# Performance work log

Hardware: AMD Instinct MI355X
Metric: run time of the kernel (lower is better)

Reference implementation:

```python
import math
import jax, jax.numpy as jnp
from jax import lax
import numpy as np

D_MODEL = 2048
BATCH = 16
SEQ = 2048
DEPTH = 2

MIX_WIDTH = D_MODEL
HEAD_DIM = 128
SSM_WIDTH = MIX_WIDTH // 4
SSM_GROUP = 16
SSM_GROUPS = SSM_WIDTH // SSM_GROUP
SSM_STATE = 64
ATTN_HEADS = (MIX_WIDTH // 2) // HEAD_DIM
ATTN_KV_HEADS = ATTN_HEADS // 4
ATTN_WIDTH = ATTN_HEADS * HEAD_DIM
KV_WIDTH = ATTN_KV_HEADS * HEAD_DIM
WINDOW = 128
BLOCK = 128
NB_SIDE = -(-WINDOW // BLOCK)
ROPE_THETA = 500000.0
ROPE_DIMS = HEAD_DIM // 4
RET_WIDTH = MIX_WIDTH - SSM_WIDTH - ATTN_WIDTH
RET_HEADS = RET_WIDTH // HEAD_DIM
RET_CHUNK = 128
RET_THETA = 10000.0
EPS = 1e-6

_IN_SIZES = (SSM_WIDTH, SSM_WIDTH,
             ATTN_WIDTH, KV_WIDTH, KV_WIDTH, ATTN_WIDTH,
             RET_WIDTH, RET_WIDTH, RET_WIDTH, RET_WIDTH)
IN_WIDTH = sum(_IN_SIZES)
_IN_SPLITS = tuple(int(s) for s in np.cumsum(_IN_SIZES)[:-1])


def rms_norm(x, w):
    xf = x.astype(jnp.float32)
    y = xf * lax.rsqrt(jnp.mean(xf * xf, axis=-1, keepdims=True) + EPS)
    return (y * w.astype(jnp.float32)).astype(x.dtype)


def rotary(x, positions, n_rot, theta):
    half = n_rot // 2
    inv = theta ** (-jnp.arange(half, dtype=jnp.float32) * 2.0 / n_rot)
    ang = positions.astype(jnp.float32)[..., None] * inv
    cos = jnp.cos(ang)[:, :, None, :]
    sin = jnp.sin(ang)[:, :, None, :]
    x1 = x[..., :half].astype(jnp.float32)
    x2 = x[..., half:n_rot].astype(jnp.float32)
    rot = jnp.concatenate([x1 * cos - x2 * sin, x2 * cos + x1 * sin], axis=-1).astype(x.dtype)
    return jnp.concatenate([rot, x[..., n_rot:]], axis=-1)


def _complex_affine_combine(e1, e2):
    a1r, a1i, b1r, b1i = e1
    a2r, a2i, b2r, b2i = e2
    return (a2r * a1r - a2i * a1i,
            a2r * a1i + a2i * a1r,
            a2r * b1r - a2i * b1i + b2r,
            a2r * b1i + a2i * b1r + b2i)


def s5_direction(u, lam_re, lam_im, log_dt, b_re, b_im, c_re, c_im, reverse):
    Bn, L, G, P = u.shape
    N = lam_re.shape[-1]
    f32 = jnp.float32
    dt = jnp.exp(log_dt.astype(f32))[:, None]
    lr = lam_re.astype(f32)
    li = lam_im.astype(f32)
    mag = jnp.exp(lr * dt)
    ang = li * dt
    ab_re = mag * jnp.cos(ang)
    ab_im = mag * jnp.sin(ang)
    nr = ab_re - 1.0
    den = lr * lr + li * li
    f_re = (nr * lr + ab_im * li) / den
    f_im = (ab_im * lr - nr * li) / den
    br = b_re.astype(f32)
    bi = b_im.astype(f32)
    bb_re = f_re[..., None] * br - f_im[..., None] * bi
    bb_im = f_re[..., None] * bi + f_im[..., None] * br
    uf = u.astype(f32)
    bu_re = jnp.einsum('blgp,gnp->blgn', uf, bb_re)
    bu_im = jnp.einsum('blgp,gnp->blgn', uf, bb_im)
    a_re = jnp.broadcast_to(ab_re, (1, L, G, N))
    a_im = jnp.broadcast_to(ab_im, (1, L, G, N))
    _, _, h_re, h_im = lax.associative_scan(
        _complex_affine_combine, (a_re, a_im, bu_re, bu_im), reverse=reverse, axis=1)
    return (jnp.einsum('blgn,gpn->blgp', h_re, c_re.astype(f32))
            - jnp.einsum('blgn,gpn->blgp', h_im, c_im.astype(f32)))


def window_attention(q, k, v, sink):
    Bn, L, H, Dh = q.shape
    Hk = k.shape[2]
    rep = H // Hk
    nb = L // BLOCK
    kw = (2 * NB_SIDE + 1) * BLOCK
    qb = q.reshape(Bn, nb, BLOCK, Hk, rep, Dh)
    pad = ((0, 0), (NB_SIDE * BLOCK, NB_SIDE * BLOCK), (0, 0), (0, 0))
    kp = jnp.pad(k, pad)
    vp = jnp.pad(v, pad)
    kb = jnp.concatenate([kp[:, i * BLOCK:i * BLOCK + L].reshape(Bn, nb, BLOCK, Hk, Dh)
                          for i in range(2 * NB_SIDE + 1)], axis=2)
    vb = jnp.concatenate([vp[:, i * BLOCK:i * BLOCK + L].reshape(Bn, nb, BLOCK, Hk, Dh)
                          for i in range(2 * NB_SIDE + 1)], axis=2)
    qi = jnp.arange(BLOCK)[:, None]
    kj = jnp.arange(kw)[None, :]
    rel = kj - NB_SIDE * BLOCK - qi
    kpos = jnp.arange(nb)[:, None, None] * BLOCK + kj[None] - NB_SIDE * BLOCK
    mask = (jnp.abs(rel)[None] <= WINDOW) & (kpos >= 0) & (kpos < L)
    s = jnp.einsum('bcqgrd,bckgd->bgrcqk', qb, kb).astype(jnp.float32) * (Dh ** -0.5)
    s = jnp.where(mask, s, -1e30)
    sk = sink.astype(jnp.float32).reshape(Hk, rep)[None, :, :, None, None, None]
    m = jnp.maximum(jnp.max(s, axis=-1, keepdims=True), sk)
    p = jnp.exp(s - m)
    p = p / (jnp.sum(p, axis=-1, keepdims=True) + jnp.exp(sk - m))
    o = jnp.einsum('bgrcqk,bckgd->bcqgrd', p.astype(v.dtype), vb)
    return o.reshape(Bn, L, H, Dh)


def bidirectional_retention(q, k, v):
    Bn, L, H, Dh = q.shape
    C = RET_CHUNK
    nc = L // C
    f32 = jnp.float32
    lg = jnp.log1p(-jnp.exp2(-5.0 - jnp.arange(H, dtype=f32)))
    qc = (q * (Dh ** -0.5)).reshape(Bn, nc, C, H, Dh)
    kc = (k * (Dh ** -0.5)).reshape(Bn, nc, C, H, Dh)
    vc = v.reshape(Bn, nc, C, H, Dh)
    idx = jnp.arange(C, dtype=f32)
    dec = jnp.exp(jnp.abs(idx[:, None] - idx[None, :])[None] * lg[:, None, None])
    sc = jnp.einsum('bnihd,bnjhd->bnhij', qc, kc) * dec
    o = jnp.einsum('bnhij,bnjhd->bnihd', sc, vc)
    w_to_end = jnp.exp((C - 1.0 - idx)[:, None] * lg[None, :])
    w_from_start = jnp.exp(idx[:, None] * lg[None, :])
    kv_fwd = jnp.einsum('bnjhd,jh,bnjhe->nbhde', kc, w_to_end, vc)
    kv_bwd = jnp.einsum('bnjhd,jh,bnjhe->nbhde', kc, w_from_start, vc)
    g_chunk = jnp.exp(C * lg)[None, :, None, None]

    def step(state, kv):
        return g_chunk * state + kv, state

    init = jnp.zeros((Bn, H, Dh, Dh), kv_fwd.dtype)
    _, s_past = lax.scan(step, init, kv_fwd)
    _, s_fut = lax.scan(step, init, kv_bwd, reverse=True)
    past_w = jnp.exp((idx + 1.0)[:, None] * lg[None, :])[:, :, None]
    fut_w = jnp.exp((C - idx)[:, None] * lg[None, :])[:, :, None]
    o = (o + jnp.einsum('bnihd,nbhde->bnihe', qc, s_past) * past_w
         + jnp.einsum('bnihd,nbhde->bnihe', qc, s_fut) * fut_w)
    return o.reshape(Bn, L, H, Dh)


def head_group_norm(o, w):
    Bn, L, H, Dh = o.shape
    of = o.astype(jnp.float32)
    mu = jnp.mean(of, axis=-1, keepdims=True)
    var = jnp.mean(jnp.square(of - mu), axis=-1, keepdims=True)
    y = ((of - mu) * lax.rsqrt(var + EPS)).reshape(Bn, L, H * Dh)
    return y * w.astype(jnp.float32)


def setup_inputs(seed: int = 0) -> dict:
    key = jax.random.key(seed)
    ks = jax.random.split(key, 24)
    f32 = jnp.float32
    G, P, N = SSM_GROUPS, SSM_GROUP, SSM_STATE

    def nrm(k, shape, s):
        return s * jax.random.normal(k, shape, f32)

    x = nrm(ks[0], (BATCH, SEQ, D_MODEL), 1.0)
    c = nrm(ks[1], (BATCH, D_MODEL), 1.0)
    offset = jax.random.randint(ks[2], (BATCH, 1), 0, 1024, dtype=jnp.int32)
    positions = offset + jnp.arange(SEQ, dtype=jnp.int32)[None, :]
    norm_w = 1.0 + nrm(ks[3], (DEPTH, D_MODEL), 0.02)
    ada_w = nrm(ks[4], (DEPTH, D_MODEL, 3 * D_MODEL), 0.5 * D_MODEL ** -0.5)
    ada_b = nrm(ks[5], (DEPTH, 3 * D_MODEL), 0.02)
    w_in = nrm(ks[6], (DEPTH, D_MODEL, IN_WIDTH), D_MODEL ** -0.5)
    w_out = nrm(ks[7], (DEPTH, MIX_WIDTH, D_MODEL), MIX_WIDTH ** -0.5)
    n_idx = jnp.arange(N, dtype=f32)
    ssm_lam_re = -0.5 + nrm(ks[8], (DEPTH, 2, G, N), 0.01)
    ssm_lam_im = jnp.pi * n_idx + nrm(ks[9], (DEPTH, 2, G, N), 0.01)
    ssm_log_dt = jax.random.uniform(ks[10], (DEPTH, 2, G), f32, math.log(1e-3), math.log(1e-1))
    ssm_b_re = nrm(ks[11], (DEPTH, 2, G, N, P), (2 * P) ** -0.5)
    ssm_b_im = nrm(ks[12], (DEPTH, 2, G, N, P), (2 * P) ** -0.5)
    ssm_c_re = nrm(ks[13], (DEPTH, 2, G, P, N), 0.5)
    ssm_c_im = nrm(ks[14], (DEPTH, 2, G, P, N), 0.5)
    ssm_d = nrm(ks[15], (DEPTH, SSM_WIDTH), 1.0)
    ssm_glu_w = nrm(ks[16], (DEPTH, SSM_WIDTH, SSM_WIDTH), SSM_WIDTH ** -0.5)
    ssm_glu_b = nrm(ks[17], (DEPTH, SSM_WIDTH), 0.02)
    attn_q_norm = 1.0 + nrm(ks[18], (DEPTH, HEAD_DIM), 0.02)
    attn_k_norm = 1.0 + nrm(ks[19], (DEPTH, HEAD_DIM), 0.02)
    attn_sink = nrm(ks[20], (DEPTH, ATTN_HEADS), 1.0)
    ret_gn_w = 1.0 + nrm(ks[21], (DEPTH, RET_WIDTH), 0.02)
    return {'x': x, 'c': c, 'positions': positions, 'norm_w': norm_w,
            'ada_w': ada_w, 'ada_b': ada_b, 'w_in': w_in, 'w_out': w_out,
            'ssm_lam_re': ssm_lam_re, 'ssm_lam_im': ssm_lam_im, 'ssm_log_dt': ssm_log_dt,
            'ssm_b_re': ssm_b_re, 'ssm_b_im': ssm_b_im, 'ssm_c_re': ssm_c_re,
            'ssm_c_im': ssm_c_im, 'ssm_d': ssm_d, 'ssm_glu_w': ssm_glu_w,
            'ssm_glu_b': ssm_glu_b, 'attn_q_norm': attn_q_norm,
            'attn_k_norm': attn_k_norm, 'attn_sink': attn_sink, 'ret_gn_w': ret_gn_w}


def reference(x, c, positions, norm_w, ada_w, ada_b, w_in, w_out,
              ssm_lam_re, ssm_lam_im, ssm_log_dt, ssm_b_re, ssm_b_im,
              ssm_c_re, ssm_c_im, ssm_d, ssm_glu_w, ssm_glu_b,
              attn_q_norm, attn_k_norm, attn_sink, ret_gn_w):
    Bn, L, _ = x.shape
    G, P = SSM_GROUPS, SSM_GROUP
    c_act = jax.nn.silu(c)
    for l in range(DEPTH):
        ada = c_act @ ada_w[l] + ada_b[l]
        shift, scale, gate = jnp.split(ada, 3, axis=-1)
        h = rms_norm(x, norm_w[l]) * (1.0 + scale[:, None, :]) + shift[:, None, :]
        z = h @ w_in[l]
        (s_u, s_gate, a_q, a_k, a_v, a_gate,
         r_q, r_k, r_v, r_gate) = jnp.split(z, _IN_SPLITS, axis=-1)

        u = s_u.reshape(Bn, L, G, P)
        y_s = (s5_direction(u, ssm_lam_re[l, 0], ssm_lam_im[l, 0], ssm_log_dt[l, 0],
                            ssm_b_re[l, 0], ssm_b_im[l, 0], ssm_c_re[l, 0], ssm_c_im[l, 0], False)
               + s5_direction(u, ssm_lam_re[l, 1], ssm_lam_im[l, 1], ssm_log_dt[l, 1],
                              ssm_b_re[l, 1], ssm_b_im[l, 1], ssm_c_re[l, 1], ssm_c_im[l, 1], True)
               + u * ssm_d[l].reshape(G, P))
        y_s = jax.nn.gelu(y_s.reshape(Bn, L, SSM_WIDTH)).astype(x.dtype)
        y_s = y_s * jax.nn.sigmoid(y_s @ ssm_glu_w[l] + ssm_glu_b[l])
        y_s = y_s * jax.nn.silu(s_gate)

        q = rms_norm(a_q.reshape(Bn, L, ATTN_HEADS, HEAD_DIM), attn_q_norm[l])
        k = rms_norm(a_k.reshape(Bn, L, ATTN_KV_HEADS, HEAD_DIM), attn_k_norm[l])
        q = rotary(q, positions, ROPE_DIMS, ROPE_THETA)
        k = rotary(k, positions, ROPE_DIMS, ROPE_THETA)
        vv = a_v.reshape(Bn, L, ATTN_KV_HEADS, HEAD_DIM)
        y_a = window_attention(q, k, vv, attn_sink[l]).reshape(Bn, L, ATTN_WIDTH)
        y_a = y_a * jax.nn.silu(a_gate)

# ... rest of the reference not shown
```

## Files before the change

kernel.hip:

```cpp
#include <hip/hip_runtime.h>
#include <hip/hip_cooperative_groups.h>
#include <cstdio>
#include <cstdint>
namespace cg = cooperative_groups;

#define LAS __attribute__((address_space(3)))
typedef unsigned short bf16_t;
typedef short bf16x8 __attribute__((ext_vector_type(8)));
typedef float f32x4 __attribute__((ext_vector_type(4)));
typedef float f32x2 __attribute__((ext_vector_type(2)));
typedef float f32x16 __attribute__((ext_vector_type(16)));
typedef unsigned u32x4 __attribute__((ext_vector_type(4)));
typedef unsigned u32x2 __attribute__((ext_vector_type(2)));

constexpr int kT = 32768, kD = 2048, kL = 2048, kB = 16, kINW = 5632;
constexpr int kLdsBytes = 144 * 1024;

constexpr int ZC_U = 0, ZC_SG = 512, ZC_AQ = 1024, ZC_AK = 2048, ZC_AV = 2304, ZC_AG = 2560, ZC_RQ = 3584, ZC_RK = 4096, ZC_RV = 4608, ZC_RG = 5120;

__device__ __forceinline__ unsigned f2bf(float f) { unsigned u = __builtin_bit_cast(unsigned, f); return (u + 0x7fffu + ((u >> 16) & 1u)) >> 16; }
__device__ __forceinline__ unsigned pk2(float lo, float hi) { unsigned r; asm("v_cvt_pk_bf16_f32 %0, %1, %2" : "=v"(r) : "v"(lo), "v"(hi)); return r; }
__device__ __forceinline__ float bflo(unsigned w) { return __builtin_bit_cast(float, w << 16); }
__device__ __forceinline__ float bfhi(unsigned w) { return __builtin_bit_cast(float, w & 0xffff0000u); }
__device__ __forceinline__ float bf2f(bf16_t h) { return __builtin_bit_cast(float, ((unsigned)h) << 16); }
// ... 448 lines not shown
  }
  __syncthreads();
  const float* W = p.in[4] + (size_t)l * 2048 * 6144 + cgp * 64 + 4 * c4;
  f32x4 acc[16];
#pragma unroll
  for (int b = 0; b < 16; ++b) acc[b] = (f32x4){0.f, 0.f, 0.f, 0.f};
  for (int i0 = 0; i0 < 64; i0 += 16) {
    f32x4 wv[16];
#pragma unroll
    for (int ii = 0; ii < 16; ++ii) wv[ii] = *(const f32x4*)(W + (size_t)(wave * 256 + 4 * (i0 + ii) + kq) * 6144);
#pragma unroll
    for (int ii = 0; ii < 16; ++ii) {
      const int k = wave * 256 + 4 * (i0 + ii) + kq;
      const f32x4 c0 = *(LAS f32x4*)(cact + k * 16), c1 = *(LAS f32x4*)(cact + k * 16 + 4), c2 = *(LAS f32x4*)(cact + k * 16 + 8), c3 = *(LAS f32x4*)(cact + k * 16 + 12);
#pragma unroll
      for (int j = 0; j < 4; ++j) { acc[j] += wv[ii] * c0[j]; acc[4 + j] += wv[ii] * c1[j]; acc[8 + j] += wv[ii] * c2[j]; acc[12 + j] += wv[ii] * c3[j]; }
    }
  }
#pragma unroll
  for (int b = 0; b < 16; ++b)
#pragma unroll
    for (int j = 0; j < 4; ++j) { float v = acc[b][j]; v += __shfl_xor(v, 16); v += __shfl_xor(v, 32); acc[b][j] = v; }
  __syncthreads();
  LAS float* red = (LAS float*)lds;
  if (kq == 0) {
#pragma unroll
    for (int b = 0; b < 16; ++b) *(LAS f32x4*)(red + (wave * 16 + b) * 64 + 4 * c4) = acc[b];
  }
  __syncthreads();
  float* ada = (float*)(p.ws + WS_ADA);
#pragma unroll
  for (int i = 0; i < 2; ++i) {
    const int o = tid + i * 512, b = o >> 6, nn = o & 63;
    float s = 0.f;
#pragma unroll
    for (int w = 0; w < 8; ++w) s += red[(w * 16 + b) * 64 + nn];
    ada[(size_t)(l * 16 + b) * 6144 + cgp * 64 + nn] = s + p.in[5][l * 6144 + cgp * 64 + nn];
  }
  __syncthreads();
}

__device__ __forceinline__ void s5mat_unit(const Params& p, int u, LAS unsigned char* lds, int tid) {
  const int l = u >> 5, g = u & 31;
  LAS float* pwre = (LAS float*)lds;
  LAS float* pwim = pwre + 2176;
  LAS float* bbre = pwim + 2176;
  LAS float* bbim = bbre + 2048;
  LAS float* cre = bbim + 2048;
  LAS float* cim = cre + 2048;
  LAS float* Kf = cim + 2048;
  LAS float* Kb = Kf + 4096;
  __syncthreads();
  if (tid < 128) {
    const int dir = tid >> 6, n = tid & 63;
    const int ig = (l * 2 + dir) * 32 + g;
    const float dt = expf(p.in[10][ig]);
    const float lr = p.in[8][ig * 64 + n], li = p.in[9][ig * 64 + n];
    for (int k = 0; k <= 16; ++k) {
      const float mag = expf(lr * dt * (float)k); float s, c; sincosf(li * dt * (float)k, &s, &c);
      pwre[(dir * 17 + k) * 64 + n] = mag * c; pwim[(dir * 17 + k) * 64 + n] = mag * s;
    }
    const float mag = expf(lr * dt); float s1, c1; sincosf(li * dt, &s1, &c1);
    const float abr = mag * c1, abi = mag * s1, nr = abr - 1.0f, den = lr * lr + li * li;
    const float fre = (nr * lr + abi * li) / den, fim = (abi * lr - nr * li) / den;
    for (int q = 0; q < 16; ++q) {
      const float br = p.in[11][((size_t)ig * 64 + n) * 16 + q], bi = p.in[12][((size_t)ig * 64 + n) * 16 + q];
      bbre[(dir * 64 + n) * 16 + q] = fre * br - fim * bi; bbim[(dir * 64 + n) * 16 + q] = fre * bi + fim * br;
    }
    float* a16 = (float*)(p.ws + WS_A16) + ((size_t)((l * 32 + g) * 2 + dir) * 64 + n) * 2;
    const float m16 = expf(lr * dt * 16.0f); float s16, c16; sincosf(li * dt * 16.0f, &s16, &c16);
    a16[0] = m16 * c16; a16[1] = m16 * s16;
  }
  for (int i = tid; i < 2048; i += 512) {
    const int dir = i >> 10, r = i & 1023;
    const size_t gi = ((size_t)((l * 2 + dir) * 32 + g)) * 1024 + r;
    cre[i] = p.in[13][gi]; cim[i] = p.in[14][gi];
  }
  __syncthreads();
  {
    const int dir = tid >> 8, tau = (tid >> 4) & 15, pp = tid & 15;
    float sq[16];
#pragma unroll
    for (int q = 0; q < 16; ++q) sq[q] = 0.f;
    for (int n = 0; n < 64; ++n) {
      const float cr = cre[(dir * 16 + pp) * 64 + n], ci = cim[(dir * 16 + pp) * 64 + n];
      const float pr = pwre[(dir * 17 + tau) * 64 + n], pi = pwim[(dir * 17 + tau) * 64 + n];
      const float xr = cr * pr - ci * pi, xi = cr * pi + ci * pr;
      const LAS f32x4* br4 = (const LAS f32x4*)(bbre + (dir * 64 + n) * 16);
      const LAS f32x4* bi4 = (const LAS f32x4*)(bbim + (dir * 64 + n) * 16);
#pragma unroll
      for (int q4 = 0; q4 < 4; ++q4) { const f32x4 br = br4[q4], bi = bi4[q4];
#pragma unroll
        for (int j = 0; j < 4; ++j) sq[q4 * 4 + j] += xr * br[j] - xi * bi[j]; }
    }
#pragma unroll
    for (int q = 0; q < 16; ++q) (dir ? Kb : Kf)[tau * 256 + pp * 16 + q] = sq[q];
  }
  __syncthreads();
  bf16_t* EE = (bf16_t*)(p.ws + WS_EE) + (size_t)(l * 32 + g) * 256 * 256;
  for (int ch = tid; ch < 8192; ch += 512) {
    const int row = ch >> 5, c8 = (ch & 31) * 8, j = c8 >> 4, q0 = c8 & 15;
    const int dir = row >> 7, part = (row >> 6) & 1, n = row & 63;
    const int kp = dir ? j : 15 - j;
    const float pr = pwre[(dir * 17 + kp) * 64 + n], pi = pwim[(dir * 17 + kp) * 64 + n];
    float f[8];
#pragma unroll
    for (int e = 0; e < 8; ++e) {
      const float br = bbre[(dir * 64 + n) * 16 + q0 + e], bi = bbim[(dir * 64 + n) * 16 + q0 + e];
      f[e] = part ? (pr * bi + pi * br) : (pr * br - pi * bi);
    }
    u32x4 w; w.x = pk2(f[0], f[1]); w.y = pk2(f[2], f[3]); w.z = pk2(f[4], f[5]); w.w = pk2(f[6], f[7]);
    *(u32x4*)(EE + (size_t)row * 256 + c8) = w;
  }
  bf16_t* MF = (bf16_t*)(p.ws + WS_MF) + (size_t)(l * 32 + g) * 256 * 512;
  for (int ch = tid; ch < 16384; ch += 512) {
    const int row = ch >> 6, c8 = (ch & 63) * 8, i = row >> 4, pp = row & 15;
    float f[8];
    if (c8 < 256) {
      const int j = c8 >> 4, q0 = c8 & 15;
#pragma unroll
      for (int e = 0; e < 8; ++e) {
        const int q = q0 + e; float v = 0.f;
        if (i >= j) v += Kf[(i - j) * 256 + pp * 16 + q];
        if (j >= i) v += Kb[(j - i) * 256 + pp * 16 + q];
        if (i == j && pp == q) v += p.in[15][l * 512 + g * 16 + pp];
        f[e] = v;
      }
    } else {
#pragma unroll
      for (int e = 0; e < 8; ++e) {
        const int cc = c8 - 256 + e, dir = cc >> 7, part = (cc >> 6) & 1, n = cc & 63;
        const int kp = dir ? 16 - i : i + 1;
        const float cr = cre[(dir * 16 + pp) * 64 + n], ci = cim[(dir * 16 + pp) * 64 + n];
        const float pr = pwre[(dir * 17 + kp) * 64 + n], pi = pwim[(dir * 17 + kp) * 64 + n];
        f[e] = part ? -(cr * pi + ci * pr) : (cr * pr - ci * pi);
      }
    }
    u32x4 w; w.x = pk2(f[0], f[1]); w.y = pk2(f[2], f[3]); w.z = pk2(f[4], f[5]); w.w = pk2(f[6], f[7]);
    *(u32x4*)(MF + (size_t)row * 512 + c8) = w;
  }
  __syncthreads();
}

__device__ __forceinline__ void phase0(const Params& p, LAS unsigned char* lds, int tid, int G) {
  for (int su = blockIdx.x; su < 256; su += G) { if (su < 192) ada_unit(p, su, lds, tid); else s5mat_unit(p, su - 192, lds, tid); }
  {
    float* ropeA = (float*)(p.ws + WS_RA); float* ropeR = (float*)(p.ws + WS_RR);
    const int* pos = (const int*)p.in[2];
  }
  LAS float* scr = (LAS float*)lds;
  {
    f32x4 tb[4][2];
    const bool split = (G == 256);
    const int bx = blockIdx.x, nmine = split ? (bx < 192 ? 35 : 17) : (7808 - bx + G - 1) / G;
#define TR_UNIT(J) ((J) < nmine ? (split ? (bx < 192 ? (J) * 192 + bx : 6720 + (J) * 64 + (bx - 192)) : bx + (J) * G) : 7808)
    tr_load(p, TR_UNIT(0), tid, tb[0]); tr_load(p, TR_UNIT(1), tid, tb[1]); tr_load(p, TR_UNIT(2), tid, tb[2]);
    for (int jb = 0; jb < nmine; jb += 4) {
#pragma unroll
      for (int j = 0; j < 4; ++j) {
        tr_load(p, TR_UNIT(jb + j + 3), tid, tb[(j + 3) & 3]);
        tr_store(p, TR_UNIT(jb + j), tid, tb[j], scr);
      }
    }
#undef TR_UNIT
  }
}

__device__ __forceinline__ void norm_phase(const Params& p, int l, const float* xin, int tid, int G) {
  const int lane = tid & 63, wave = tid >> 6;
  bf16_t* H = (bf16_t*)(p.ws + WS_H);
  const float* ada = (const float*)(p.ws + WS_ADA) + (size_t)l * 16 * 6144;
  const float* nw = p.in[3] + l * 2048;
  const int stride = G * 8;
  const int* pos = (const int*)p.in[2];
  float* ropeA = (float*)(p.ws + WS_RA); float* ropeR = (float*)(p.ws + WS_RR);
  const float invr = powf(10000.0f, -(float)lane * (2.0f / 128.0f)), inva = powf(500000.0f, -(float)(lane & 15) * (2.0f / 32.0f));
  int row = blockIdx.x * 8 + wave;
  f32x4 v[8], vn[8];
  if (row < kT) {
#pragma unroll
    for (int i = 0; i < 8; ++i) v[i] = __builtin_nontemporal_load((const f32x4*)(xin + (size_t)row * 2048 + (i * 64 + lane) * 4));
  }
  for (; row < kT; row += stride) {
    const int nrow = row + stride;
    if (nrow < kT) {
#pragma unroll
      for (int i = 0; i < 8; ++i) vn[i] = __builtin_nontemporal_load((const f32x4*)(xin + (size_t)nrow * 2048 + (i * 64 + lane) * 4));
    }
    if (l == 0) {
      const float fpos = (float)pos[row];
      float sv, cv; sincosf(fpos * invr, &sv, &cv);
      f32x2 o; o.x = cv; o.y = sv; *(f32x2*)(ropeR + ((size_t)row * 64 + lane) * 2) = o;
      float sa, ca; sincosf(fpos * inva, &sa, &ca);
      if (lane < 16) { f32x2 oa; oa.x = ca; oa.y = sa; *(f32x2*)(ropeA + ((size_t)row * 16 + lane) * 2) = oa; }
    }
    const int b = row >> 11;
    float ss = 0.f;
#pragma unroll
    for (int i = 0; i < 8; ++i) ss += v[i][0] * v[i][0] + v[i][1] * v[i][1] + v[i][2] * v[i][2] + v[i][3] * v[i][3];
    ss = wave_sum(ss);
    const float rstd = rsqrtf(ss * (1.0f / 2048.0f) + 1e-6f);
    u32x2 ow[8];
#pragma unroll
    for (int i = 0; i < 8; ++i) {
      const int col = (i * 64 + lane) * 4;
      const f32x4 w4 = *(const f32x4*)(nw + col), sh = *(const f32x4*)(ada + (size_t)b * 6144 + col), sc = *(const f32x4*)(ada + (size_t)b * 6144 + 2048 + col);
      const f32x4 y = v[i] * rstd * w4 * (sc + 1.0f) + sh;
      ow[i].x = pk2(y[0], y[1]); ow[i].y = pk2(y[2], y[3]);
    }
#pragma unroll
    for (int i = 0; i < 8; ++i) *(u32x2*)(H + (size_t)row * 2048 + (i * 64 + lane) * 4) = ow[i];
#pragma unroll
    for (int i = 0; i < 8; ++i) v[i] = vn[i];
  }
}

__device__ __forceinline__ void unpack8(const u32x4 v, float (&f)[8]) { f[0] = bflo(v.x); f[1] = bfhi(v.x); f[2] = bflo(v.y); f[3] = bfhi(v.y); f[4] = bflo(v.z); f[5] = bfhi(v.z); f[6] = bflo(v.w); f[7] = bfhi(v.w); }
__device__ __forceinline__ u32x4 pack8(const float (&f)[8]) { u32x4 w; w.x = pk2(f[0], f[1]); w.y = pk2(f[2], f[3]); w.z = pk2(f[4], f[5]); w.w = pk2(f[6], f[7]); return w; }
__device__ __forceinline__ void prep_phase(const Params& p, int l, LAS unsigned char* lds, int tid, int G) {
  bf16_t* Z = (bf16_t*)(p.ws + WS_Z);
  bf16_t* AVT = (bf16_t*)(p.ws + WS_AVT);
  bf16_t* RKF = (bf16_t*)(p.ws + WS_RKF);
  bf16_t* RKB = (bf16_t*)(p.ws + WS_RKB);
  bf16_t* RVT = (bf16_t*)(p.ws + WS_RVT);
  const float* ropeA = (const float*)(p.ws + WS_RA);
  const float* ropeR = (const float*)(p.ws + WS_RR);
  const float* qn = p.in[18] + l * 128; const float* kn = p.in[19] + l * 128;
  const int c = tid & 15, rsub = tid >> 4;
  const float qs = 0.08838834764831845f;
  LAS bf16_t* tile = (LAS bf16_t*)lds;
  for (int unit = blockIdx.x; unit < 512; unit += G) {
    const int tok0 = unit * 64, b = tok0 >> 11;
    for (int kind = 1; kind < 2; ++kind) {
      float wn[8], wqf[8];
      { const f32x4 a = *(const f32x4*)(qn + 8 * c), bq = *(const f32x4*)(qn + 8 * c + 4);
        wqf[0] = a[0]; wqf[1] = a[1]; wqf[2] = a[2]; wqf[3] = a[3]; wqf[4] = bq[0]; wqf[5] = bq[1]; wqf[6] = bq[2]; wqf[7] = bq[3]; }
      { const f32x4 a = *(const f32x4*)((kind ? kn : qn) + 8 * c), bq = *(const f32x4*)((kind ? kn : qn) + 8 * c + 4);
        wn[0] = a[0]; wn[1] = a[1]; wn[2] = a[2]; wn[3] = a[3]; wn[4] = bq[0]; wn[5] = bq[1]; wn[6] = bq[2]; wn[7] = bq[3]; }
      const int nit = kind ? 4 : 16;
      for (int it0 = 0; it0 < nit; it0 += 4) {
        u32x4 vv[4]; f32x4 rr[4][4];
#pragma unroll
        for (int q = 0; q < 4; ++q) {
          const int R = (it0 + q) * 32 + rsub, hh = R >> 6, ts = R & 63, tok = tok0 + ts;
          vv[q] = *(const u32x4*)(Z + (size_t)tok * kINW + (kind ? ZC_AK : ZC_AQ) + hh * 128 + 8 * c);
          const float* rp = ropeA + ((size_t)tok * 16 + 8 * (c & 1)) * 2;
          rr[q][0] = *(const f32x4*)rp; rr[q][1] = *(const f32x4*)(rp + 4); rr[q][2] = *(const f32x4*)(rp + 8); rr[q][3] = *(const f32x4*)(rp + 12);
        }
#pragma unroll
        for (int q = 0; q < 4; ++q) {
          const int R = (it0 + q) * 32 + rsub, hh = R >> 6, ts = R & 63, tok = tok0 + ts;
          float f[8]; unpack8(vv[q], f);
          float ss = 0.f;
#pragma unroll
          for (int j = 0; j < 8; ++j) ss += f[j] * f[j];
          ss += __shfl_xor(ss, 1); ss += __shfl_xor(ss, 2); ss += __shfl_xor(ss, 4); ss += __shfl_xor(ss, 8);
          const float rstd = rsqrtf(ss * (1.0f / 128.0f) + 1e-6f);
          const f32x4 r0 = rr[q][0], r1 = rr[q][1], r2 = rr[q][2], r3 = rr[q][3];
          const float cs[8] = {r0[0], r0[2], r1[0], r1[2], r2[0], r2[2], r3[0], r3[2]};
          const float sn[8] = {r0[1], r0[3], r1[1], r1[3], r2[1], r2[3], r3[1], r3[3]};
          const float sgn = (c & 2) ? 1.0f : -1.0f;
#pragma unroll
          for (int j = 0; j < 8; ++j) {
            const float y = f[j] * rstd * wn[j];
            const float pr = __shfl_xor(y, 2);
            f[j] = (c < 4) ? (y * cs[j] + sgn * pr * sn[j]) : y * wqf[j];
          }
          *(u32x4*)(Z + (size_t)tok * kINW + (kind ? ZC_AK : ZC_AQ) + hh * 128 + 8 * c) = pack8(f);
        }
      }
    }
    for (int it0 = 0; it0 < 16; it0 += 4) {
      u32x4 vv[4]; f32x4 rr[4][4];
#pragma unroll
      for (int q = 0; q < 4; ++q) {
        const int R = (it0 + q) * 32 + rsub, hh = R >> 6, ts = R & 63, tok = tok0 + ts;
        vv[q] = *(const u32x4*)(Z + (size_t)tok * kINW + (hh < 4 ? ZC_RQ + hh * 128 : ZC_RK + (hh - 4) * 128) + 8 * c);
        const float* rp = ropeR + ((size_t)tok * 64 + 8 * (c & 7)) * 2;
        rr[q][0] = *(const f32x4*)rp; rr[q][1] = *(const f32x4*)(rp + 4); rr[q][2] = *(const f32x4*)(rp + 8); rr[q][3] = *(const f32x4*)(rp + 12);
      }
#pragma unroll
      for (int q = 0; q < 4; ++q) {
        const int R = (it0 + q) * 32 + rsub, hh = R >> 6, ts = R & 63, tok = tok0 + ts;
        float f[8]; unpack8(vv[q], f);
        const f32x4 r0 = rr[q][0], r1 = rr[q][1], r2 = rr[q][2], r3 = rr[q][3];
        const float cs[8] = {r0[0], r0[2], r1[0], r1[2], r2[0], r2[2], r3[0], r3[2]};
        const float sn[8] = {r0[1], r0[3], r1[1], r1[3], r2[1], r2[3], r3[1], r3[3]};
        const float sgn = (c & 8) ? 1.0f : -1.0f;
#pragma unroll
        for (int j = 0; j < 8; ++j) { const float pr = __shfl_xor(f[j], 8); f[j] = (f[j] * cs[j] + sgn * pr * sn[j]) * qs; }
        const u32x4 o = pack8(f);
        *(u32x4*)(Z + (size_t)tok * kINW + (hh < 4 ? ZC_RQ + hh * 128 : ZC_RK + (hh - 4) * 128) + 8 * c) = o;
      }
    }
  }
}

__device__ __forceinline__ void attn_phase(const Params& p, int l, LAS unsigned char* lds, int tid, int G) {
  const int lane = tid & 63, wave = tid >> 6, l31 = lane & 31, hh = lane >> 5;
  const bf16_t* Z = (const bf16_t*)(p.ws + WS_Z);
  const bf16_t* AVT = (const bf16_t*)(p.ws + WS_AVT);
  bf16_t* YC = (bf16_t*)(p.ws + WS_H);
  const float* qn = p.in[18] + l * 128; const float* kn = p.in[19] + l * 128; const float* sink = p.in[20] + l * 8;
  const float mq = wave_max(fmaxf(fabsf(qn[lane]), fabsf(qn[lane + 64]))), mk = wave_max(fmaxf(fabsf(kn[lane]), fabsf(kn[lane + 64])));
  const float smax = 11.313708499f * mq * mk * 1.01f + 0.1f;
  LAS unsigned char* Pw = lds + 69632 + wave * 4608;
  LAS float* Dn = (LAS float*)(lds + 69632 + 8 * 4608 + wave * 128);
  __syncthreads();
  const int vcu = (G % 8 == 0) ? ((int)blockIdx.x % 8) * (G / 8) + (int)blockIdx.x / 8 : (int)blockIdx.x;
  const int upb = (1024 + G - 1) / G;
  for (int ui = 0; ui < upb; ++ui) {
    const int unit = vcu * upb + ui;
    if (unit >= 1024) break;
    const int qb = unit & 31, kvh = (unit >> 5) & 1, b = unit >> 6;
    const int hq = kvh * 4 + (wave >> 1), q0 = qb * 64 + (wave & 1) * 32;
    const float sk = sink[hq] * 1.4426950408889634f, shift = fmaxf(smax * 1.4426950408889634f, sk);
    const bf16_t* qrow = Z + (size_t)(b * 2048 + q0 + l31) * kINW + ZC_AQ + hq * 128 + 8 * hh;
    bf16x8 Qf[8];
#pragma unroll
    for (int ks = 0; ks < 8; ++ks) Qf[ks] = ldg8(qrow + 16 * ks);
    {
      const float* rp = (const float*)(p.ws + WS_RA) + ((size_t)(b * 2048 + q0 + l31) * 16 + 8 * hh) * 2;
      const f32x4 r0 = *(const f32x4*)rp, r1 = *(const f32x4*)(rp + 4), r2 = *(const f32x4*)(rp + 8), r3 = *(const f32x4*)(rp + 12);
      const f32x4 wl0 = *(const f32x4*)(qn + 8 * hh), wl1 = *(const f32x4*)(qn + 8 * hh + 4), wh0 = *(const f32x4*)(qn + 16 + 8 * hh), wh1 = *(const f32x4*)(qn + 16 + 8 * hh + 4);
      float ssq = 0.f;
#pragma unroll
      for (int ks = 0; ks < 8; ++ks) { float f[8]; unpack8(__builtin_bit_cast(u32x4, Qf[ks]), f);
#pragma unroll
        for (int j = 0; j < 8; ++j) ssq += f[j] * f[j]; }
      ssq += __shfl_xor(ssq, 32);
      const float sc = rsqrtf(ssq * (1.0f / 128.0f) + 1e-6f) * (0.08838834764831845f * 1.4426950408889634f);
#pragma unroll
      for (int ks = 2; ks < 8; ++ks) { float f[8]; unpack8(__builtin_bit_cast(u32x4, Qf[ks]), f);
#pragma unroll
        for (int j = 0; j < 8; ++j) f[j] *= sc;
        Qf[ks] = __builtin_bit_cast(bf16x8, pack8(f)); }
      float x1[8], x2[8]; unpack8(__builtin_bit_cast(u32x4, Qf[0]), x1); unpack8(__builtin_bit_cast(u32x4, Qf[1]), x2);
      const float cs[8] = {r0[0], r0[2], r1[0], r1[2], r2[0], r2[2], r3[0], r3[2]};
      const float sn[8] = {r0[1], r0[3], r1[1], r1[3], r2[1], r2[3], r3[1], r3[3]};
      const float wl[8] = {wl0[0], wl0[1], wl0[2], wl0[3], wl1[0], wl1[1], wl1[2], wl1[3]};
      const float wh[8] = {wh0[0], wh0[1], wh0[2], wh0[3], wh1[0], wh1[1], wh1[2], wh1[3]};
#pragma unroll
      for (int j = 0; j < 8; ++j) { const float a = x1[j] * sc * wl[j], bq = x2[j] * sc * wh[j]; x1[j] = a * cs[j] - bq * sn[j]; x2[j] = bq * cs[j] + a * sn[j]; }
      Qf[0] = __builtin_bit_cast(bf16x8, pack8(x1)); Qf[1] = __builtin_bit_cast(bf16x8, pack8(x2));
    }
    f32x16 O[4];
#pragma unroll
    for (int nt = 0; nt < 4; ++nt) O[nt] = zero16();
    float lsum = 0.f;
    const int qpos = q0 + l31;
    const int kt_lo = qb >= 2 ? 0 : 2 - qb, kt_hi = (33 - qb) < 4 ? (33 - qb) : 4;
    const int kr_ = tid >> 4, kc8 = (tid & 15) * 8;
    const bf16_t* kgp = Z + (long)(b * 2048 + qb * 64 - 128 + kr_) * (long)kINW + ZC_AK + kvh * 128 + kc8;
    const bf16_t* vgp = kgp + (ZC_AV - ZC_AK);
    u32x4 kreg[2], vreg[2];
#pragma unroll
    for (int i = 0; i < 2; ++i) { kreg[i] = *(const u32x4*)(kgp + (long)(kt_lo * 64 + i * 32) * (long)kINW); vreg[i] = *(const u32x4*)(vgp + (long)(kt_lo * 64 + i * 32) * (long)kINW); }
#pragma unroll
    for (int i = 0; i < 2; ++i) { *(LAS u32x4*)(lds + ((kr_ + i * 32) * 136 + kc8) * 2) = kreg[i]; *(LAS u32x4*)(lds + 17408 + ((kr_ + i * 32) * 136 + kc8) * 2) = vreg[i]; }
    if (kt_lo < kt_hi) {
#pragma unroll
      for (int i = 0; i < 2; ++i) { kreg[i] = *(const u32x4*)(kgp + (long)((kt_lo + 1) * 64 + i * 32) * (long)kINW); vreg[i] = *(const u32x4*)(vgp + (long)((kt_lo + 1) * 64 + i * 32) * (long)kINW); }
    }
    __syncthreads();
    for (int kt = kt_lo; kt <= kt_hi; ++kt) {
      const int key0 = qb * 64 - 128 + kt * 64;
      LAS unsigned char* Ks = lds + ((kt - kt_lo) & 1) * 34816;
// ... 228 lines not shown
#pragma unroll
      for (int ps = 0; ps < 4; ++ps) gv[ps] = *(const u32x4*)(Z + (tokb + 16 * wave + 4 * ps + rs4) * kINW + ZC_RG + h * 128 + 8 * c);
#pragma unroll
      for (int ps = 0; ps < 4; ++ps) {
        const int row = 16 * wave + 4 * ps + rs4;
        const f32x4 x0 = *(const LAS f32x4*)(Of + row * 132 + 8 * c), x1 = *(const LAS f32x4*)(Of + row * 132 + 8 * c + 4);
        float f[8] = {x0[0], x0[1], x0[2], x0[3], x1[0], x1[1], x1[2], x1[3]};
        float sm = 0.f;
#pragma unroll
        for (int j = 0; j < 8; ++j) sm += f[j];
        sm += __shfl_xor(sm, 1); sm += __shfl_xor(sm, 2); sm += __shfl_xor(sm, 4); sm += __shfl_xor(sm, 8);
        const float mu = sm * (1.0f / 128.0f);
        float vs = 0.f;
#pragma unroll
        for (int j = 0; j < 8; ++j) { f[j] -= mu; vs += f[j] * f[j]; }
        vs += __shfl_xor(vs, 1); vs += __shfl_xor(vs, 2); vs += __shfl_xor(vs, 4); vs += __shfl_xor(vs, 8);
        const float rs = rsqrtf(vs * (1.0f / 128.0f) + 1e-6f);
        float fg[8]; unpack8(gv[ps], fg);
#pragma unroll
        for (int j = 0; j < 8; ++j) f[j] = f[j] * rs * wn[j] * fg[j];
        ov[ps] = pack8(f);
      }
#pragma unroll
      for (int ps = 0; ps < 4; ++ps) *(u32x4*)(YC + (tokb + 16 * wave + 4 * ps + rs4) * 2048 + 1536 + h * 128 + 8 * c) = ov[ps];
    }
  }
}

__device__ __forceinline__ void s5_phase(const Params& p, int l, LAS unsigned char* lds, int tid, int G) {
  const int lane = tid & 63, wave = tid >> 6, l31 = lane & 31, hh = lane >> 5;
  const bf16_t* Z = (const bf16_t*)(p.ws + WS_Z);
  bf16_t* YS = (bf16_t*)(p.ws + WS_YS);
  LAS unsigned char* Us = lds;
  LAS float* Hc = (LAS float*)(lds + 67584);
  for (int unit = blockIdx.x; unit < 512; unit += G) {
    const int g = unit & 31, b = unit >> 5;
    const bf16_t* EEp = (const bf16_t*)(p.ws + WS_EE) + (size_t)(l * 32 + g) * 65536;
    const bf16_t* MFp = (const bf16_t*)(p.ws + WS_MF) + (size_t)(l * 32 + g) * 131072;
    const bf16_t* mrow = MFp + (32 * wave + l31) * 512 + 8 * hh;
    __syncthreads();
    {
      u32x4 uv[8];
#pragma unroll
      for (int i = 0; i < 8; ++i) { const int idx = tid + 512 * i, tok = idx >> 1, half = idx & 1; uv[i] = *(const u32x4*)(Z + (size_t)(b * 2048 + tok) * kINW + g * 16 + half * 8); }
#pragma unroll
      for (int i = 0; i < 8; ++i) { const int idx = tid + 512 * i, tok = idx >> 1, half = idx & 1; *(LAS u32x4*)(Us + (tok >> 4) * 528 + (tok & 15) * 32 + half * 16) = uv[i]; }
    }
    __syncthreads();
    f32x16 acc[4];
#pragma unroll
    for (int nt = 0; nt < 4; ++nt) acc[nt] = zero16();
#pragma unroll 1
    for (int dir = 0; dir < 2; ++dir) {
      {
        const int rt = wave >> 1, ct0 = (wave & 1) * 2;
        f32x16 a2[2]; a2[0] = zero16(); a2[1] = zero16();
        const bf16_t* arow = EEp + (dir * 128 + 32 * rt + l31) * 256 + 8 * hh;
#pragma unroll
        for (int ks = 0; ks < 16; ++ks) {
          const bf16x8 a = ldg8(arow + 16 * ks);
#pragma unroll
          for (int t2 = 0; t2 < 2; ++t2) a2[t2] = mfma32(a, lds8(Us + (32 * (ct0 + t2) + l31) * 528 + ks * 32 + hh * 16), a2[t2]);
        }
#pragma unroll
        for (int t2 = 0; t2 < 2; ++t2)
#pragma unroll
          for (int g4 = 0; g4 < 4; ++g4) {
            f32x4 v; v[0] = a2[t2][4 * g4]; v[1] = a2[t2][4 * g4 + 1]; v[2] = a2[t2][4 * g4 + 2]; v[3] = a2[t2][4 * g4 + 3];
            *(LAS f32x4*)(Hc + (32 * (ct0 + t2) + l31) * 132 + 32 * rt + 8 * g4 + 4 * hh) = v;
          }
      }
      __syncthreads();
      if (wave == 0) {
        const float* a16 = (const float*)(p.ws + WS_A16) + ((size_t)((l * 32 + g) * 2 + dir) * 64 + lane) * 2;
        const float ar = a16[0], ai = a16[1];
        float cr = 0.f, ci = 0.f;
        for (int c8 = 0; c8 < 16; ++c8) {
          float hr[8], hi[8];
#pragma unroll
          for (int j = 0; j < 8; ++j) { const int c = dir ? 127 - (c8 * 8 + j) : c8 * 8 + j; hr[j] = Hc[c * 132 + lane]; hi[j] = Hc[c * 132 + 64 + lane]; }
#pragma unroll
          for (int j = 0; j < 8; ++j) {
            const int c = dir ? 127 - (c8 * 8 + j) : c8 * 8 + j;
            Hc[c * 132 + lane] = cr; Hc[c * 132 + 64 + lane] = ci;
            const float nr = ar * cr - ai * ci + hr[j], ni = ar * ci + ai * cr + hi[j];
            cr = nr; ci = ni;
          }
        }
      }
      if (dir == 0) {
        for (int ks = 0; ks < 16; ++ks) {
          const bf16x8 a = ldg8(mrow + 16 * ks);
#pragma unroll
          for (int nt = 0; nt < 4; ++nt) acc[nt] = mfma32(a, lds8(Us + (32 * nt + l31) * 528 + ks * 32 + hh * 16), acc[nt]);
        }
      }
      __syncthreads();
      for (int ks = 0; ks < 8; ++ks) {
        const bf16x8 a = ldg8(mrow + 256 + dir * 128 + 16 * ks);
#pragma unroll
        for (int nt = 0; nt < 4; ++nt) {
          const LAS float* cp = Hc + (32 * nt + l31) * 132 + 16 * ks + 8 * hh;
          const f32x4 c0 = *(const LAS f32x4*)cp, c1 = *(const LAS f32x4*)(cp + 4);
          u32x4 w; w.x = pk2(c0[0], c0[1]); w.y = pk2(c0[2], c0[3]); w.z = pk2(c1[0], c1[1]); w.w = pk2(c1[2], c1[3]);
          acc[nt] = mfma32(a, __builtin_bit_cast(bf16x8, w), acc[nt]);
        }
      }
      __syncthreads();
    }
#pragma unroll
    for (int nt = 0; nt < 4; ++nt)
#pragma unroll
      for (int g4 = 0; g4 < 4; ++g4) {
        const int row0 = 32 * wave + 8 * g4 + 4 * hh, i = row0 >> 4, p0 = row0 & 15, c = 32 * nt + l31;
        const size_t tok = (size_t)b * 2048 + 16 * c + i;
        u32x2 w; w.x = pk2(gelu_tanh_f(acc[nt][4 * g4]), gelu_tanh_f(acc[nt][4 * g4 + 1])); w.y = pk2(gelu_tanh_f(acc[nt][4 * g4 + 2]), gelu_tanh_f(acc[nt][4 * g4 + 3]));
        *(u32x2*)(YS + tok * 512 + g * 16 + p0) = w;
      }
  }
}

extern __shared__ __attribute__((aligned(16))) unsigned char dyn_lds[];
__global__ void __launch_bounds__(512, 2) mega(Params p) {
  cg::grid_group grid = cg::this_grid();
  LAS unsigned char* lds = (LAS unsigned char*)dyn_lds;
  volatile LAS unsigned* bst = (volatile LAS unsigned*)(lds + kLdsBytes - 64);
  if (threadIdx.x < 16) bst[threadIdx.x] = 0u;
  __syncthreads();
  (void)xcd_barrier_post((unsigned*)(p.ws + WS_CTL), bst);
#define GSYNC() do { XcdBarrier xb_; xb_.bar = (unsigned*)(p.ws + WS_CTL); xb_.x = xb_xcc_id(); xb_.st = bst; xcd_barrier(xb_); } while (0)
  const int G = gridDim.x;
#define tid opaque_tid()
#define WSL() ({ Params q_ = p; __attribute__((address_space(1))) unsigned char* g_ = (__attribute__((address_space(1))) unsigned char*)q_.ws; asm volatile("" : "+s"(g_)); q_.ws = (unsigned char*)g_; q_; })
#ifndef PHMASK
#define PHMASK 0xFFFF
#endif
#ifndef REPMASK
#define REPMASK 0
#endif
#ifndef XSYNC
#define XSYNC 0
#endif
#if PHMASK & 1
  phase0(WSL(), lds, tid, G);
#if REPMASK & 1
  phase0(WSL(), lds, tid, G);
#endif
#endif
  if (p.ws == nullptr) grid.sync();
  GSYNC();
  for (int l = 0; l < 2; ++l) {
    const float* xin = l == 0 ? p.in[0] : p.out;
#if PHMASK & 2
    norm_phase(WSL(), l, xin, tid, G);
#if REPMASK & 2
    norm_phase(WSL(), l, xin, tid, G);
#endif
#endif
    GSYNC();
#if PHMASK & 4
    {
      const Params q = WSL();
      pg8::Gemm g{(const bf16_t*)(q.ws + WS_H), (const bf16_t*)(q.ws + WS_WIN) + (size_t)l * 5632 * 2048, kT, kINW, 2048};
      pg8::StaticOrder S; S.init(kT, kINW, G, (int)blockIdx.x);
      EpiZ E{(bf16_t*)(q.ws + WS_Z)};
      pg8::gemm_phase<EpiZ, pg8::StaticOrder, true, true>(lds, g, S, E);
#if REPMASK & 4
      pg8::gemm_phase<EpiZ, pg8::StaticOrder, true, true>(lds, g, S, E);
#endif
    }
#endif
    GSYNC();
#if PHMASK & 8
    prep_phase(WSL(), l, lds, tid, G);
#endif
    GSYNC();
#if PHMASK & 16
    attn_phase(WSL(), l, lds, tid, G);
#if REPMASK & 16
    attn_phase(WSL(), l, lds, tid, G);
#endif
#endif
#if PHMASK & 32
    retstate_phase(WSL(), lds, tid, G);
#if REPMASK & 32
    retstate_phase(WSL(), lds, tid, G);
#endif
#endif
#if PHMASK & 64
    s5_phase(WSL(), l, lds, tid, G);
#if REPMASK & 64
    s5_phase(WSL(), l, lds, tid, G);
#endif
#endif
    GSYNC();
#if PHMASK & 256
    {
      const Params q = WSL();
      pg8::Gemm g{(const bf16_t*)(q.ws + WS_YS), (const bf16_t*)(q.ws + WS_GLU) + (size_t)l * 512 * 512, kT, 512, 512};
      pg8::StaticOrder S; S.init(kT, 512, G, (int)blockIdx.x);
      EpiGlu E{(const bf16_t*)(q.ws + WS_YS), (const bf16_t*)(q.ws + WS_Z), q.in[17] + l * 512, (bf16_t*)(q.ws + WS_H)};
      __syncthreads();
      pg8::gemm_phase<EpiGlu, pg8::StaticOrder, true, true>(lds, g, S, E);
#if REPMASK & 256
      pg8::gemm_phase<EpiGlu, pg8::StaticOrder, true, true>(lds, g, S, E);
#endif
    }
#endif
    __syncthreads();
#if PHMASK & 512
    retout_phase(WSL(), l, lds, tid, G);
#if REPMASK & 512
    retout_phase(WSL(), l, lds, tid, G);
#endif
#endif
    GSYNC();
#if PHMASK & 1024
    {
      const Params q = WSL();
      pg8::Gemm g{(const bf16_t*)(q.ws + WS_H), (const bf16_t*)(q.ws + WS_WOUT) + (size_t)l * 2048 * 2048, kT, 2048, 2048};
      pg8::StaticOrder S; S.init(kT, 2048, G, (int)blockIdx.x);
      EpiOut E{xin, q.out, (const float*)(q.ws + WS_ADA) + (size_t)l * 16 * 6144 + 4096};
      __syncthreads();
      pg8::gemm_phase<EpiOut, pg8::StaticOrder, true, true>(lds, g, S, E);
#if REPMASK & 1024
      if (l == 0) pg8::gemm_phase<EpiOut, pg8::StaticOrder, true, true>(lds, g, S, E);
#endif
    }
#endif
    GSYNC();
    for (int xs = 0; xs < XSYNC; ++xs) GSYNC();
  }
#undef tid
#undef WSL
}

extern "C" void kernel_launch(void* const* d_in, const int* in_sizes, int n_in, void* d_out, int out_size, void* d_ws, size_t ws_size, hipStream_t stream) {
  static int grid_blocks = 0;
  if (grid_blocks == 0) {
    if (n_in != 22 || ws_size < WS_END) { fprintf(stderr, "kernel_launch: unexpected n_in %d or ws_size %zu (need %zu)\n", n_in, ws_size, (size_t)WS_END); grid_blocks = -1; return; }
    int dev = 0, cus = 0, per_cu = 0;
    (void)hipGetDevice(&dev);
    (void)hipDeviceGetAttribute(&cus, hipDeviceAttributeMultiprocessorCount, dev);
    (void)hipFuncSetAttribute((const void*)mega, hipFuncAttributeMaxDynamicSharedMemorySize, kLdsBytes);
    (void)hipOccupancyMaxActiveBlocksPerMultiprocessor(&per_cu, (const void*)mega, 512, kLdsBytes);
    if (per_cu < 1) fprintf(stderr, "kernel_launch: occupancy query says %d blocks per CU\n", per_cu);
    (void)hipGetLastError();
    grid_blocks = cus;
  }
  if (grid_blocks < 0) return;
  (void)hipMemsetAsync((unsigned char*)d_ws + WS_CTL, 0, CTL_BYTES, stream);
  Params p{};
  for (int i = 0; i < 22; ++i) p.in[i] = (const float*)d_in[i];
  p.out = (float*)d_out; p.ws = (unsigned char*)d_ws;
  void* args[] = {&p};
  hipError_t e = hipLaunchCooperativeKernel((void*)mega, dim3(grid_blocks), dim3(512), args, kLdsBytes, stream);
  if (e != hipSuccess) fprintf(stderr, "cooperative launch failed: %s (grid %d)\n", hipGetErrorString(e), grid_blocks);
}
```

Measured before the change: 2.864 ms.

## Give each block a contiguous row range in norm and stage modulation in LDS

The norm phase now gives each block a contiguous range of kT/G rows, all from a single batch. The combined norm-weight times (1+scale) vector and the shift vector are precomputed once into LDS, so the per-row global loads of the weight and adaLN vectors go away. The grid size is forced to a power of two no larger than the CU count so that rows divide evenly. The split of phase-0 transpose units between the two block groups is also rebalanced. The changes risk leaving CUs idle if the CU count is not a power of two, and they add block-level barriers.

After: 2.765 ms. 3.5% less time.

```diff
diff --git a/kernel.hip b/kernel.hip
--- a/kernel.hip
+++ b/kernel.hip
@@ -624,8 +624,8 @@
   {
     f32x4 tb[4][2];
     const bool split = (G == 256);
-    const int bx = blockIdx.x, nmine = split ? (bx < 192 ? 35 : 17) : (7808 - bx + G - 1) / G;
-#define TR_UNIT(J) ((J) < nmine ? (split ? (bx < 192 ? (J) * 192 + bx : 6720 + (J) * 64 + (bx - 192)) : bx + (J) * G) : 7808)
+    const int bx = blockIdx.x, nmine = split ? (bx < 192 ? 33 : 23) : (7808 - bx + G - 1) / G;
+#define TR_UNIT(J) ((J) < nmine ? (split ? (bx < 192 ? (J) * 192 + bx : 6336 + (J) * 64 + (bx - 192)) : bx + (J) * G) : 7808)
     tr_load(p, TR_UNIT(0), tid, tb[0]); tr_load(p, TR_UNIT(1), tid, tb[1]); tr_load(p, TR_UNIT(2), tid, tb[2]);
     for (int jb = 0; jb < nmine; jb += 4) {
 #pragma unroll
@@ -638,24 +638,29 @@
   }
 }
 
-__device__ __forceinline__ void norm_phase(const Params& p, int l, const float* xin, int tid, int G) {
+__device__ __forceinline__ void norm_phase(const Params& p, int l, const float* xin, LAS unsigned char* lds, int tid, int G) {
   const int lane = tid & 63, wave = tid >> 6;
   bf16_t* H = (bf16_t*)(p.ws + WS_H);
   const float* ada = (const float*)(p.ws + WS_ADA) + (size_t)l * 16 * 6144;
   const float* nw = p.in[3] + l * 2048;
-  const int stride = G * 8;
   const int* pos = (const int*)p.in[2];
   float* ropeA = (float*)(p.ws + WS_RA); float* ropeR = (float*)(p.ws + WS_RR);
   const float invr = powf(10000.0f, -(float)lane * (2.0f / 128.0f)), inva = powf(500000.0f, -(float)(lane & 15) * (2.0f / 32.0f));
-  int row = blockIdx.x * 8 + wave;
+  const int rpb = kT / G;
+  const int row0 = blockIdx.x * rpb, b = row0 >> 11;
+  LAS float* csl = (LAS float*)lds;
+  LAS float* shl = csl + 2048;
+  __syncthreads();
+  for (int k = tid; k < 2048; k += 512) { csl[k] = nw[k] * (1.0f + ada[(size_t)b * 6144 + 2048 + k]); shl[k] = ada[(size_t)b * 6144 + k]; }
+  __syncthreads();
   f32x4 v[8], vn[8];
-  if (row < kT) {
-#pragma unroll
-    for (int i = 0; i < 8; ++i) v[i] = __builtin_nontemporal_load((const f32x4*)(xin + (size_t)row * 2048 + (i * 64 + lane) * 4));
-  }
-  for (; row < kT; row += stride) {
-    const int nrow = row + stride;
-    if (nrow < kT) {
+  int row = row0 + wave;
+  const int rend = row0 + rpb;
+#pragma unroll
+  for (int i = 0; i < 8; ++i) v[i] = __builtin_nontemporal_load((const f32x4*)(xin + (size_t)row * 2048 + (i * 64 + lane) * 4));
+  for (; row < rend; row += 8) {
+    const int nrow = row + 8;
+    if (nrow < rend) {
 #pragma unroll
       for (int i = 0; i < 8; ++i) vn[i] = __builtin_nontemporal_load((const f32x4*)(xin + (size_t)nrow * 2048 + (i * 64 + lane) * 4));
     }
@@ -666,7 +671,6 @@
       float sa, ca; sincosf(fpos * inva, &sa, &ca);
       if (lane < 16) { f32x2 oa; oa.x = ca; oa.y = sa; *(f32x2*)(ropeA + ((size_t)row * 16 + lane) * 2) = oa; }
     }
-    const int b = row >> 11;
     float ss = 0.f;
 #pragma unroll
     for (int i = 0; i < 8; ++i) ss += v[i][0] * v[i][0] + v[i][1] * v[i][1] + v[i][2] * v[i][2] + v[i][3] * v[i][3];
@@ -676,8 +680,8 @@
 #pragma unroll
     for (int i = 0; i < 8; ++i) {
       const int col = (i * 64 + lane) * 4;
-      const f32x4 w4 = *(const f32x4*)(nw + col), sh = *(const f32x4*)(ada + (size_t)b * 6144 + col), sc = *(const f32x4*)(ada + (size_t)b * 6144 + 2048 + col);
-      const f32x4 y = v[i] * rstd * w4 * (sc + 1.0f) + sh;
+      const f32x4 c4 = *(const LAS f32x4*)(csl + col), s4 = *(const LAS f32x4*)(shl + col);
+      const f32x4 y = v[i] * rstd * c4 + s4;
       ow[i].x = pk2(y[0], y[1]); ow[i].y = pk2(y[2], y[3]);
     }
 #pragma unroll
@@ -685,6 +689,7 @@
 #pragma unroll
     for (int i = 0; i < 8; ++i) v[i] = vn[i];
   }
+  __syncthreads();
 }
 
 __device__ __forceinline__ void unpack8(const u32x4 v, float (&f)[8]) { f[0] = bflo(v.x); f[1] = bfhi(v.x); f[2] = bflo(v.y); f[3] = bfhi(v.y); f[4] = bflo(v.z); f[5] = bfhi(v.z); f[6] = bflo(v.w); f[7] = bfhi(v.w); }
@@ -1219,9 +1224,9 @@
   for (int l = 0; l < 2; ++l) {
     const float* xin = l == 0 ? p.in[0] : p.out;
 #if PHMASK & 2
-    norm_phase(WSL(), l, xin, tid, G);
+    norm_phase(WSL(), l, xin, lds, tid, G);
 #if REPMASK & 2
-    norm_phase(WSL(), l, xin, tid, G);
+    norm_phase(WSL(), l, xin, lds, tid, G);
 #endif
 #endif
     GSYNC();
@@ -1313,7 +1318,8 @@
     (void)hipOccupancyMaxActiveBlocksPerMultiprocessor(&per_cu, (const void*)mega, 512, kLdsBytes);
     if (per_cu < 1) fprintf(stderr, "kernel_launch: occupancy query says %d blocks per CU\n", per_cu);
     (void)hipGetLastError();
-    grid_blocks = cus;
+    grid_blocks = 256;
+    while (grid_blocks > cus) grid_blocks >>= 1;
   }
   if (grid_blocks < 0) return;
   (void)hipMemsetAsync((unsigned char*)d_ws + WS_CTL, 0, CTL_BYTES, stream);
```
